# Optimization experiments

Hardware: AMD Instinct MI355X
Metric: run time of the kernel (lower is better)

Reference implementation:

```python
"""One inference step (DEPTH layers) of a hybrid causal decoder trunk serving two request groups with shared weights.

Layer l (pre-RMSNorm, plain residual adds):
  x = x + 1/2 * SwiGLU_1(RMSNorm(x))                       # macaron first half-step FFN
  h = RMSNorm(x); z = h @ w_in                              # single combined input projection
     z = [ssm_in (SSM_WIDTH) | gmlp_u (GMLP_WIDTH) | gmlp_v (GMLP_WIDTH) | gate_ssm (D_MODEL) | gate_gmlp (D_MODEL)]
  branch A: S5 diagonal complex SSM, 128 groups of 16 channels, each group drives one 64-dim complex state
            (ZOH, per-group step size), associative scan over positions, y = Re(C s) + D u, GELU, GLU -> D_MODEL
  branch B: gMLP spatial gating in causal chunks of 128 positions, 16 head groups of 128 channels,
            s = u * (tril(W_s) v + b), projected -> D_MODEL
  x = x + w_out( sigmoid(gate_ssm) * A + sigmoid(gate_gmlp) * B )
  x = x + 1/2 * SwiGLU_2(RMSNorm(x))                        # macaron second half-step FFN
Final RMSNorm.

Inputs:  x_prompt (BATCH, SEQ, D_MODEL) at positions 0..SEQ-1 (fresh sequences),
         x_sample (DEC_BATCH, DEC_SEQ, D_MODEL) at positions PAST_LEN..PAST_LEN+DEC_SEQ-1,
         state_ssm_re / state_ssm_im (DEPTH, DEC_BATCH, SSM_GROUPS, SSM_STATE): complex SSM state after PAST_LEN tokens.
Output tuple:
  y_prompt            (BATCH, SEQ, D_MODEL)
  y_sample            (DEC_BATCH, DEC_SEQ, D_MODEL)
  ssm_prompt_re/_im   (DEPTH, BATCH, SSM_GROUPS, SSM_STATE)     final SSM state of the prompt group
  ssm_sample_re/_im   (DEPTH, DEC_BATCH, SSM_GROUPS, SSM_STATE) updated SSM state of the sample group
  gmlp_v_sample       (DEPTH, DEC_BATCH, DEC_SEQ, GMLP_WIDTH)   normalised v rows opening the new 128-chunk
"""
import math
import jax, jax.numpy as jnp
from jax import lax

D_MODEL = 4096
BATCH = 4
SEQ = 2048
DEPTH = 1
DEC_BATCH = 128
DEC_SEQ = 1

SSM_WIDTH = D_MODEL // 2
SSM_GROUP = 16
SSM_GROUPS = SSM_WIDTH // SSM_GROUP
SSM_STATE = 64
GMLP_WIDTH = D_MODEL // 2
GMLP_HEAD = 128
GMLP_HEADS = GMLP_WIDTH // GMLP_HEAD
CHUNK = 128
D_FF = 11008
IN_WIDTH = SSM_WIDTH + 2 * GMLP_WIDTH + 2 * D_MODEL
EPS = 1e-6


def rmsnorm(x, g):
    xf = x.astype(jnp.float32)
    r = lax.rsqrt(jnp.mean(xf * xf, axis=-1, keepdims=True) + EPS)
    return (xf * r * g.astype(jnp.float32)).astype(x.dtype)


def swiglu(x, w_gate, w_up, w_down):
    return (jax.nn.silu(x @ w_gate) * (x @ w_up)) @ w_down


def s5_discretise(lam_re, lam_im, log_dt, b_re, b_im):
    """Zero-order hold: Abar = exp(L dt), Bbar = (Abar - 1) / L * B (complex, split re/im)."""
    lam_re = lam_re.astype(jnp.float32); lam_im = lam_im.astype(jnp.float32)
    dt = jnp.exp(log_dt.astype(jnp.float32))[:, None]
    mag = jnp.exp(dt * lam_re)
    abar_re = mag * jnp.cos(dt * lam_im)
    abar_im = mag * jnp.sin(dt * lam_im)
    nr, ni = abar_re - 1.0, abar_im
    den = lam_re * lam_re + lam_im * lam_im
    coef_re = (nr * lam_re + ni * lam_im) / den
    coef_im = (ni * lam_re - nr * lam_im) / den
    b_re = b_re.astype(jnp.float32); b_im = b_im.astype(jnp.float32)
    bbar_re = coef_re[..., None] * b_re - coef_im[..., None] * b_im
    bbar_im = coef_re[..., None] * b_im + coef_im[..., None] * b_re
    return abar_re, abar_im, bbar_re, bbar_im


def _cscan_combine(e1, e2):
    a1r, a1i, b1r, b1i = e1
    a2r, a2i, b2r, b2i = e2
    return (a1r * a2r - a1i * a2i,
            a1r * a2i + a1i * a2r,
            a2r * b1r - a2i * b1i + b2r,
            a2r * b1i + a2i * b1r + b2i)


def s5_branch(u, x0_re, x0_im, lam_re, lam_im, log_dt, b_re, b_im, c_re, c_im, d_skip, w_glu):
    """u: (B, L, SSM_WIDTH); x0: (B, G, P) state before the first position. Returns (B, L, D_MODEL), final state."""
    bsz, L, _ = u.shape
    abar_re, abar_im, bbar_re, bbar_im = s5_discretise(lam_re, lam_im, log_dt, b_re, b_im)
    ug = u.astype(jnp.float32).reshape(bsz, L, SSM_GROUPS, SSM_GROUP)
    bu_re = jnp.einsum('blgh,gph->blgp', ug, bbar_re)
    bu_im = jnp.einsum('blgh,gph->blgp', ug, bbar_im)
    x0_re = x0_re.astype(jnp.float32); x0_im = x0_im.astype(jnp.float32)
    bu_re = bu_re.at[:, 0].add(abar_re * x0_re - abar_im * x0_im)
    bu_im = bu_im.at[:, 0].add(abar_re * x0_im + abar_im * x0_re)
    a_re = jnp.broadcast_to(abar_re, bu_re.shape)
    a_im = jnp.broadcast_to(abar_im, bu_im.shape)
    _, _, s_re, s_im = lax.associative_scan(_cscan_combine, (a_re, a_im, bu_re, bu_im), axis=1)
    y = (jnp.einsum('blgp,ghp->blgh', s_re, c_re.astype(jnp.float32))
         - jnp.einsum('blgp,ghp->blgh', s_im, c_im.astype(jnp.float32))
         + d_skip.astype(jnp.float32) * ug)
    y = jax.nn.gelu(y).reshape(bsz, L, SSM_WIDTH).astype(u.dtype)
    z = y @ w_glu
    out = z[..., :D_MODEL] * jax.nn.sigmoid(z[..., D_MODEL:])
    return out, s_re[:, -1], s_im[:, -1]


def gmlp_branch(u, v, norm_v, w_s, b_s, w_gout):
    """Causal chunked spatial gating. u, v: (B, L, GMLP_WIDTH), L starts at a chunk boundary."""
    bsz, L, _ = v.shape
    v = rmsnorm(v, norm_v)
    Lp = -(-L // CHUNK) * CHUNK
    nc = Lp // CHUNK
    vp = jnp.pad(v, ((0, 0), (0, Lp - L), (0, 0))).reshape(bsz, nc, CHUNK, GMLP_HEADS, GMLP_HEAD)
    mask = jnp.tril(jnp.ones((CHUNK, CHUNK), dtype=w_s.dtype))
    ws = w_s * mask
    mixed = jnp.einsum('gts,bnsge->bntge', ws, vp) + b_s.T[:, :, None]
    mixed = mixed.reshape(bsz, Lp, GMLP_WIDTH)[:, :L]
    return (u * mixed) @ w_gout, v


def layer(x, x0_re, x0_im, prm):
    (n1, f1g, f1u, f1d, nmix, w_in, lam_re, lam_im, log_dt, b_re, b_im, c_re, c_im, d_skip, w_glu,
     gnv, w_s, b_s, w_gout, w_out, n2, f2g, f2u, f2d) = prm
    x = x + 0.5 * swiglu(rmsnorm(x, n1), f1g, f1u, f1d)
    h = rmsnorm(x, nmix)
    z = h @ w_in
    o1 = SSM_WIDTH
    o2 = o1 + GMLP_WIDTH
    o3 = o2 + GMLP_WIDTH
    o4 = o3 + D_MODEL
    ssm_in = z[..., :o1]
    gu = jax.nn.gelu(z[..., o1:o2])
    gv = jax.nn.gelu(z[..., o2:o3])
    g_ssm = jax.nn.sigmoid(z[..., o3:o4])
    g_gmlp = jax.nn.sigmoid(z[..., o4:])
    ya, s_re, s_im = s5_branch(ssm_in, x0_re, x0_im, lam_re, lam_im, log_dt, b_re, b_im,
                               c_re, c_im, d_skip, w_glu)
    yb, v_rows = gmlp_branch(gu, gv, gnv, w_s, b_s, w_gout)
    merged = g_ssm * ya + g_gmlp * yb
    x = x + merged @ w_out
    x = x + 0.5 * swiglu(rmsnorm(x, n2), f2g, f2u, f2d)
    return x, s_re, s_im, v_rows


def setup_inputs(seed: int = 0) -> dict:
    key = jax.random.key(seed)
    ks = iter(jax.random.split(key, 40))
    f32 = jnp.float32

    def nrm(shape, scale):
        return jax.random.normal(next(ks), shape, f32) * scale

    def gain(shape):
        return 1.0 + nrm(shape, 0.02)

    n_idx = jnp.arange(SSM_STATE, dtype=f32)
    lam_re = -0.5 * jnp.exp(nrm((DEPTH, SSM_GROUPS, SSM_STATE), 0.05))
    lam_im = math.pi * n_idx + nrm((DEPTH, SSM_GROUPS, SSM_STATE), 0.01)
    log_dt = jax.random.uniform(next(ks), (DEPTH, SSM_GROUPS), f32, math.log(1e-3), math.log(1e-1))
    return {
        "x_prompt": nrm((BATCH, SEQ, D_MODEL), 1.0),
        "x_sample": nrm((DEC_BATCH, DEC_SEQ, D_MODEL), 1.0),
        "state_ssm_re": nrm((DEPTH, DEC_BATCH, SSM_GROUPS, SSM_STATE), 0.3),
        "state_ssm_im": nrm((DEPTH, DEC_BATCH, SSM_GROUPS, SSM_STATE), 0.3),
        "norm_ffn1": gain((DEPTH, D_MODEL)),
        "ffn1_gate": nrm((DEPTH, D_MODEL, D_FF), D_MODEL ** -0.5),
        "ffn1_up": nrm((DEPTH, D_MODEL, D_FF), D_MODEL ** -0.5),
        "ffn1_down": nrm((DEPTH, D_FF, D_MODEL), D_FF ** -0.5),
        "norm_mix": gain((DEPTH, D_MODEL)),
        "w_in": nrm((DEPTH, D_MODEL, IN_WIDTH), D_MODEL ** -0.5),
        "ssm_lambda_re": lam_re,
        "ssm_lambda_im": lam_im,
        "ssm_log_dt": log_dt,
        "ssm_b_re": nrm((DEPTH, SSM_GROUPS, SSM_STATE, SSM_GROUP), (2 * SSM_GROUP) ** -0.5),
        "ssm_b_im": nrm((DEPTH, SSM_GROUPS, SSM_STATE, SSM_GROUP), (2 * SSM_GROUP) ** -0.5),
        "ssm_c_re": nrm((DEPTH, SSM_GROUPS, SSM_GROUP, SSM_STATE), (2 * SSM_STATE) ** -0.5),
        "ssm_c_im": nrm((DEPTH, SSM_GROUPS, SSM_GROUP, SSM_STATE), (2 * SSM_STATE) ** -0.5),
        "ssm_d": gain((DEPTH, SSM_GROUPS, SSM_GROUP)),
        "ssm_w_glu": nrm((DEPTH, SSM_WIDTH, 2 * D_MODEL), SSM_WIDTH ** -0.5),
        "gmlp_norm_v": gain((DEPTH, GMLP_WIDTH)),
        "gmlp_w_s": nrm((DEPTH, GMLP_HEADS, CHUNK, CHUNK), CHUNK ** -0.5),
        "gmlp_b_s": 1.0 + nrm((DEPTH, GMLP_HEADS, CHUNK), 0.02),
        "gmlp_w_out": nrm((DEPTH, GMLP_WIDTH, D_MODEL), GMLP_WIDTH ** -0.5),
        "w_out": nrm((DEPTH, D_MODEL, D_MODEL), D_MODEL ** -0.5),
        "norm_ffn2": gain((DEPTH, D_MODEL)),
        "ffn2_gate": nrm((DEPTH, D_MODEL, D_FF), D_MODEL ** -0.5),
        "ffn2_up": nrm((DEPTH, D_MODEL, D_FF), D_MODEL ** -0.5),
        "ffn2_down": nrm((DEPTH, D_FF, D_MODEL), D_FF ** -0.5),
        "norm_final": gain((D_MODEL,)),
    }


def reference(x_prompt, x_sample, state_ssm_re, state_ssm_im,
              norm_ffn1, ffn1_gate, ffn1_up, ffn1_down, norm_mix, w_in,
              ssm_lambda_re, ssm_lambda_im, ssm_log_dt, ssm_b_re, ssm_b_im, ssm_c_re, ssm_c_im,
              ssm_d, ssm_w_glu, gmlp_norm_v, gmlp_w_s, gmlp_b_s, gmlp_w_out, w_out,
              norm_ffn2, ffn2_gate, ffn2_up, ffn2_down, norm_final):
    yp, ys = x_prompt, x_sample
    zero_state = jnp.zeros((x_prompt.shape[0], SSM_GROUPS, SSM_STATE), jnp.float32)
    p_re, p_im, s_re, s_im, v_s = [], [], [], [], []
    for l in range(DEPTH):
        prm = (norm_ffn1[l], ffn1_gate[l], ffn1_up[l], ffn1_down[l], norm_mix[l], w_in[l],
               ssm_lambda_re[l], ssm_lambda_im[l], ssm_log_dt[l], ssm_b_re[l], ssm_b_im[l],
               ssm_c_re[l], ssm_c_im[l], ssm_d[l], ssm_w_glu[l],
               gmlp_norm_v[l], gmlp_w_s[l], gmlp_b_s[l], gmlp_w_out[l], w_out[l],
               norm_ffn2[l], ffn2_gate[l], ffn2_up[l], ffn2_down[l])
        yp, pr, pi, _ = layer(yp, zero_state, zero_state, prm)
        ys, sr, si, vr = layer(ys, state_ssm_re[l], state_ssm_im[l], prm)
        p_re.append(pr); p_im.append(pi); s_re.append(sr); s_im.append(si); v_s.append(vr)
    y_prompt = rmsnorm(yp, norm_final)
    y_sample = rmsnorm(ys, norm_final)
    return (y_prompt, y_sample, jnp.stack(p_re), jnp.stack(p_im), jnp.stack(s_re), jnp.stack(s_im), jnp.stack(v_s))
```

## Files before the change

kernel.hip:

```cpp
#include <hip/hip_runtime.h>
#include <cstdio>
#include <cstdint>

#ifndef MK_SPLIT
#define MK_SPLIT 0
#endif

namespace pg8 {
#define PG8_LAS __attribute__((address_space(3)))
typedef unsigned short bf16_t;
typedef short bf16x8 __attribute__((ext_vector_type(8)));
typedef float f32x4 __attribute__((ext_vector_type(4)));
typedef unsigned u32x4 __attribute__((ext_vector_type(4)));
typedef unsigned u32x2 __attribute__((ext_vector_type(2)));
constexpr int BM = 256, BK = 64, HALF = 128, HTB = HALF * BK * 2  , STAGE_BYTES = 8 * HTB, NXCD = 8, WGM = 4;

__host__ __device__ __forceinline__ int lds_byte(int r, int c) { const int st = (r >> 4) * 2 + (c >> 5), rr = r & 15, cc = c & 31, ob = rr * 64 + cc * 2; return st * 1024 + (ob ^ (((ob >> 9) & 1) << 5)); }
__host__ __device__ __forceinline__ void stage_rc(int b, int& R, int& C) { const int st = b / 1024, sb = b % 1024, swz = sb ^ (((sb >> 9) & 1) << 5); R = (st >> 1) * 16 + swz / 64; C = (st & 1) * 32 + (swz % 64) / 2; }
__host__ __device__ __forceinline__ int perm32(int rho) { const int n = rho >> 4, i = rho & 15; return 8 * (i >> 2) + 4 * n + (i & 3); }

struct Unit { int pm, pn, kt0, nkt, flags; };
struct Gemm { const bf16_t* A; const bf16_t* Bt; int M, N, K; };

struct StaticOrder {
// ... 27 lines not shown
};

struct SampleOrderGated : SampleOrder {
    const unsigned* ctr; unsigned nconv, base; int g0, sg; mutable unsigned seen;
    __device__ __forceinline__ void a_ready(const Unit& u) const {
        const unsigned need = base + (u.pn < g0 ? 0u : (unsigned)(1 + (u.pn - g0) / sg) * nconv);
        if (seen < need) {
            unsigned v;
            while ((v = __hip_atomic_load(ctr, __ATOMIC_RELAXED, __HIP_MEMORY_SCOPE_AGENT)) < need) __builtin_amdgcn_s_sleep(16);
            __builtin_amdgcn_fence(__ATOMIC_ACQUIRE, "workgroup");
            seen = v;
        }
    }
};

struct SampleOrderSampGate : SampleOrder {
    const unsigned* ctr; unsigned need; mutable bool open;
    __device__ __forceinline__ void a_ready(const Unit& u) const {
        if (!open && u.pm == 32) {
            while (__hip_atomic_load(ctr, __ATOMIC_RELAXED, __HIP_MEMORY_SCOPE_AGENT) < need) __builtin_amdgcn_s_sleep(16);
            __builtin_amdgcn_fence(__ATOMIC_ACQUIRE, "workgroup");
            open = true;
        }
    }
};

__device__ __forceinline__ unsigned cvt_pk_bf16(float lo, float hi) { unsigned r; asm volatile("v_cvt_pk_bf16_f32 %0, %1, %2" : "=v"(r) : "v"(lo), "v"(hi)); return r; }
__device__ __forceinline__ float bflo(unsigned w) { return __uint_as_float(w << 16); }
__device__ __forceinline__ float bfhi(unsigned w) { return __uint_as_float(w & 0xffff0000u); }
__device__ __forceinline__ float fsigmoid(float x) { return __builtin_amdgcn_rcpf(1.0f + __builtin_amdgcn_exp2f(-1.44269504089f * x)); }
__device__ __forceinline__ float fsilu(float x) { return x * fsigmoid(x); }
__device__ __forceinline__ float fgelu(float x) { const float u = x * (1.0f + 0.044715f * x * x); return x * fsigmoid(1.5957691216057308f * u); }
__device__ __forceinline__ u32x4 pack8(const f32x4 a, const f32x4 b) { u32x4 w; w.x = cvt_pk_bf16(a[0], a[1]); w.y = cvt_pk_bf16(a[2], a[3]); w.z = cvt_pk_bf16(b[0], b[1]); w.w = cvt_pk_bf16(b[2], b[3]); return w; }
__device__ __forceinline__ void unpack8(const u32x4 w, f32x4& a, f32x4& b) { a = (f32x4){bflo(w.x), bfhi(w.x), bflo(w.y), bfhi(w.y)}; b = (f32x4){bflo(w.z), bfhi(w.z), bflo(w.w), bfhi(w.w)}; }


struct EpiSwiGLU {
    static constexpr bool PERM = true, AFTER_DRAIN = false;
    bf16_t* O; int ldc;
    __device__ __forceinline__ void operator()(const f32x4 (&acc)[2][2][4][2], const Unit& u, int wr, int wc, int fr, int fq) const {
        const int row0 = u.pm * BM + wr * 64 + fr, col0 = u.pn * HALF + wc * 32 + 8 * fq; const bool half = u.flags & 1;
// ... 58 lines not shown
#pragma unroll
                for (int bj = 0; bj < 2; ++bj) { *(f32x4*)(rowp + bj * HALF) = acc[0][bj][m][0]; *(f32x4*)(rowp + bj * HALF + 4) = acc[0][bj][m][1]; } }
            return;
        }
#pragma unroll
        for (int ai = 0; ai < 2; ++ai) { if (ai == 1 && half) continue;
#pragma unroll
            for (int m = 0; m < 4; ++m) { const size_t off = (size_t)(row0 + ai * HALF + m * 16) * ldc + col0;
#pragma unroll
                for (int bj = 0; bj < 2; ++bj) { f32x4 g0, g1; unpack8(*(const u32x4*)(GG + off + bj * HALF), g0, g1);
                    *(u32x4*)(T + off + bj * HALF) = pack8(g0 * acc[ai][bj][m][0], g1 * acc[ai][bj][m][1]); } } }
    }
};
struct EpiGlu {
    static constexpr bool PERM = true, AFTER_DRAIN = false;
    const bf16_t* GS; const bf16_t* T; bf16_t* MG; int ldc; float* PARTU;
    __device__ __forceinline__ void operator()(const f32x4 (&acc)[2][2][4][2], const Unit& u, int wr, int wc, int fr, int fq) const {
        if (u.flags & 2) {
            float* base = PARTU + ((size_t)(u.flags >> 8) * HALF + wr * 64 + fr) * (2 * ldc) + u.pn * BM + wc * 32 + 8 * fq;
#pragma unroll
            for (int m = 0; m < 4; ++m) { float* rowp = base + (size_t)(m * 16) * (2 * ldc);
#pragma unroll
                for (int bj = 0; bj < 2; ++bj) { *(f32x4*)(rowp + bj * HALF) = acc[0][bj][m][0]; *(f32x4*)(rowp + bj * HALF + 4) = acc[0][bj][m][1]; } }
            return;
        }
        const int row0 = u.pm * BM + wr * 64 + fr, col0 = u.pn * HALF + wc * 32 + 8 * fq; const bool half = u.flags & 1;
#pragma unroll
        for (int ai = 0; ai < 2; ++ai) { if (ai == 1 && half) continue;
#pragma unroll
            for (int m = 0; m < 4; ++m) { const size_t off = (size_t)(row0 + ai * HALF + m * 16) * ldc + col0;
                f32x4 g0, g1, t0, t1; unpack8(*(const u32x4*)(GS + off), g0, g1);
                unpack8(*(const u32x4*)(T + off), t0, t1);
                f32x4 v0, v1;
#pragma unroll
                for (int j = 0; j < 4; ++j) { v0[j] = g0[j] * (acc[ai][0][m][0][j] * fsigmoid(acc[ai][1][m][0][j])) + t0[j]; v1[j] = g1[j] * (acc[ai][0][m][1][j] * fsigmoid(acc[ai][1][m][1][j])) + t1[j]; }
                *(u32x4*)(MG + off) = pack8(v0, v1); } }
    }
};
struct EpiRes {
    static constexpr bool PERM = true, AFTER_DRAIN = false;
    bf16_t* X; int ldc; float scale; float* PART; const float* Xp;
    __device__ __forceinline__ void operator()(const f32x4 (&acc)[2][2][4][2], const Unit& u, int wr, int wc, int fr, int fq) const {
        const int col0 = u.pn * BM + wc * 32 + 8 * fq;
        if (u.flags & 2) {
            float* base = PART + ((size_t)(u.flags >> 8) * HALF + wr * 64 + fr) * ldc + col0;
#pragma unroll
            for (int m = 0; m < 4; ++m) { float* rowp = base + (size_t)(m * 16) * ldc;
// ... 151 lines not shown
constexpr size_t WS_BB = WS_AT + 65536;
constexpr size_t WS_RS = 3 * MiB;
constexpr size_t WS_E = 4 * MiB;
constexpr size_t WS_WGU1 = 12 * MiB, WS_WD1 = 184 * MiB, WS_WIN = 270 * MiB, WS_WGLU = 382 * MiB, WS_WGOUT = 414 * MiB, WS_WOUT = 430 * MiB, WS_WGU2 = 462 * MiB, WS_WD2 = 634 * MiB;
constexpr size_t WS_XRES = 720 * MiB;
constexpr size_t WS_XSAMP = WS_XRES + (size_t)M * D * 2;
constexpr size_t WS_H = 852 * MiB;
constexpr size_t WS_ACT = 918 * MiB;
constexpr size_t WS_U = 918 * MiB, WS_GU = 951 * MiB, WS_GV = 984 * MiB, WS_GS = 1017 * MiB, WS_GG = 1083 * MiB, WS_Y = 1149 * MiB, WS_S2 = 1182 * MiB, WS_T = 1215 * MiB;
constexpr size_t WS_PART = 1281 * MiB;
constexpr int NSPLIT = 16;
constexpr size_t WS_PARTW = 1313 * MiB;
constexpr int NSPLITW = 4;
constexpr size_t WS_PARTG = 1343 * MiB;
constexpr int NSPLITG = 4;
constexpr size_t WS_PARTU = 790 * MiB;
constexpr int NSPLITU = 8;
static_assert(WS_XSAMP + (size_t)NSAMP * D * 4 <= WS_PARTU && WS_PARTU + (size_t)NSPLITU * NSAMP * 2 * D * 4 <= 852 * MiB, "ws map 5");
constexpr size_t WS_END = 1352 * MiB;
static_assert(WS_E + (size_t)NB * NCH * NGRP * NST * 8 <= WS_WGU1 && WS_WGU1 + (size_t)2 * DFF * D * 2 <= WS_WD1 && WS_WD1 + (size_t)D * DFF * 2 <= WS_WIN && WS_WIN + (size_t)INW * D * 2 <= WS_WGLU, "ws map 1");
static_assert(WS_WGLU + (size_t)2 * D * SW * 2 <= WS_WGOUT && WS_WGOUT + (size_t)D * GW * 2 <= WS_WOUT && WS_WOUT + (size_t)D * D * 2 <= WS_WGU2 && WS_WGU2 + (size_t)2 * DFF * D * 2 <= WS_WD2 && WS_WD2 + (size_t)D * DFF * 2 <= WS_XRES, "ws map 2");
static_assert(WS_XRES + (size_t)M * D * 4 <= WS_H && WS_H + (size_t)M * D * 2 <= WS_ACT && WS_ACT + (size_t)M * DFF * 2 <= WS_PART, "ws map 3");
static_assert(WS_U + (size_t)M * SW * 2 <= WS_GU && WS_GU + (size_t)M * GW * 2 <= WS_GV && WS_GV + (size_t)M * GW * 2 <= WS_GS && WS_GS + (size_t)M * D * 2 <= WS_GG && WS_GG + (size_t)M * D * 2 <= WS_Y &&
              WS_Y + (size_t)M * SW * 2 <= WS_S2 && WS_S2 + (size_t)M * GW * 2 <= WS_T && WS_T + (size_t)M * D * 2 <= WS_PART && WS_PART + (size_t)NSPLIT * NSAMP * D * 4 <= WS_PARTW && WS_PARTW + (size_t)NSPLITW * NSAMP * INW * 4 <= WS_PARTG && WS_PARTG + (size_t)NSPLITG * NSAMP * D * 4 <= WS_END, "ws map 4");
#ifndef MK_GATE_G0
#define MK_GATE_G0 7
#endif
#ifndef MK_GATE_SG
#define MK_GATE_SG 7
#endif
constexpr int GATE_G0 = MK_GATE_G0, GATE_SG = MK_GATE_SG;
constexpr int NPN1 = 2 * 11008 / 256;
constexpr int CW_GATE2 = 96;
constexpr int CW_GATE = 64;
constexpr int CW_BAR = 4096;

constexpr int RING_OFF = 0, RING_BYTES = 131072;
constexpr int LDSCTL_OFF = RING_BYTES, MISC_OFF = LDSCTL_OFF + 320;
constexpr int LDS_BYTES = 147456;
static_assert(MISC_OFF + 128 <= LDS_BYTES, "LDS map");
static_assert((CW_BAR + 3456) * 4 <= (int)CTL_ZERO_BYTES, "barrier words inside the per-call memset");

#define GAS __attribute__((address_space(1)))
#define LAS __attribute__((address_space(3)))
typedef unsigned short bf16;
typedef unsigned v4u __attribute__((ext_vector_type(4)));
typedef unsigned v2u __attribute__((ext_vector_type(2)));
typedef float f32x4 __attribute__((ext_vector_type(4)));
// ... 292 lines not shown
__device__ __forceinline__ void final_norm_phase(Frame& F, const Args& A, int nsplit, float scale) {
    (void)nsplit;
    norm_sample_row<true>(F, A.in[28], scale, nullptr, F.out);
    f32x4 gn[16]; load_gain8(A.in[28], F.lane, gn);
    for (int m = F.gw; m < NPROMPT; m += F.ngw) {
        f32x4 v[16]; load_xrow(F, m, v);
        const float r = row_rnorm(v);
#pragma unroll
        for (int j = 0; j < 8; ++j) { f32x4* o = (f32x4*)(F.out + (size_t)m * D + 8 * (64 * j + F.lane)); o[0] = v[2 * j] * r * gn[2 * j]; o[1] = v[2 * j + 1] * r * gn[2 * j + 1]; }
    }
}

#define MFMA_PIN(a, b) do { __builtin_amdgcn_sched_barrier(0); asm volatile("" :: "v"(a), "v"(b)); } while (0)
#define MFMA_SETTLE() do { __builtin_amdgcn_sched_barrier(0); asm volatile("s_nop 15"); __builtin_amdgcn_sched_barrier(0); } while (0)
constexpr int BUP = 132, SSM_BU_BYTES = 16 * BUP * 4, SSM_LDS_W = SSM_BU_BYTES + 4352;
__device__ __forceinline__ void ssm_load_bfrag(Frame& F, int g, int lane, bf16x8 (&bf)[8]) {
    const int q = lane >> 4, hs = (q & 1) * 8; const bool lo = q >= 2;
#pragma unroll
    for (int cb = 0; cb < 8; ++cb) { const int col = 16 * cb + (lane & 15), p = col & 63, im = col >> 6;
        const float* src = (const float*)(F.ws + WS_BB) + (size_t)(g * NST + p) * 32 + im * 16 + hs;
        const f32x4 x0 = *(const f32x4*)src, x1 = *(const f32x4*)(src + 4);
        float v[8] = {x0.x, x0.y, x0.z, x0.w, x1.x, x1.y, x1.z, x1.w};
        unsigned w[4];
#pragma unroll
        for (int j = 0; j < 4; ++j) { const unsigned hi = cvt_pk_bf16(v[2 * j], v[2 * j + 1]);
            const unsigned l2 = cvt_pk_bf16(v[2 * j] - bflo(hi), v[2 * j + 1] - bfhi(hi)); w[j] = lo ? l2 : hi; }
        v4u ww = (v4u){w[0], w[1], w[2], w[3]}; bf[cb] = __builtin_bit_cast(bf16x8, ww); }
}
__device__ __forceinline__ bf16x8 ssm_load_afrag(const bf16* U, int row0, int g, int lane) {
    return *(const bf16x8*)(U + (size_t)(row0 + (lane & 15)) * SW + g * GCH + 8 * ((lane >> 4) & 1));
}
__device__ __forceinline__ void ssm_bu16(const bf16x8 afr, const bf16x8 (&bf)[8], LAS float* bubuf, int lane) {
    LAS float* wp = bubuf + (4 * (lane >> 4)) * BUP + (lane & 15);
    f32x4 d[8];
#pragma unroll
    for (int cb = 0; cb < 8; ++cb) { d[cb] = __builtin_amdgcn_mfma_f32_16x16x32_bf16(afr, bf[cb], (f32x4){0.f, 0.f, 0.f, 0.f}, 0, 0, 0); MFMA_PIN(afr, bf[cb]); }
// ... 15 lines not shown
#pragma unroll
    for (int q = 0; q < 4; ++q) { const f32x4 u = up[q];
        r0 = fmaf(u.x, bbr[4 * q + 0], r0); r1 = fmaf(u.y, bbr[4 * q + 1], r1); r0 = fmaf(u.z, bbr[4 * q + 2], r0); r1 = fmaf(u.w, bbr[4 * q + 3], r1);
        i0 = fmaf(u.x, bbi[4 * q + 0], i0); i1 = fmaf(u.y, bbi[4 * q + 1], i1); i0 = fmaf(u.z, bbi[4 * q + 2], i0); i1 = fmaf(u.w, bbi[4 * q + 3], i1); }
    bur = r0 + r1; bui = i0 + i1;
}
__device__ __forceinline__ void ssm_load_bb(Frame& F, int g, int lane, float (&bbr)[16], float (&bbi)[16]) {
    const f32x4* p = (const f32x4*)((const float*)(F.ws + WS_BB) + (size_t)(g * NST + lane) * 32);
#pragma unroll
    for (int q = 0; q < 4; ++q) { const f32x4 a = p[q], b = p[4 + q]; bbr[4 * q] = a.x; bbr[4 * q + 1] = a.y; bbr[4 * q + 2] = a.z; bbr[4 * q + 3] = a.w; bbi[4 * q] = b.x; bbi[4 * q + 1] = b.y; bbi[4 * q + 2] = b.z; bbi[4 * q + 3] = b.w; }
}
__device__ __forceinline__ void p5_phase(Frame& F) {
    LAS float* bubuf = (LAS float*)(F.lds + RING_OFF + F.wave * SSM_LDS_W);
    const bf16* U = (const bf16*)(F.ws + WS_U);
    const int g = F.gw & (NGRP - 1);
    bf16x8 bf[8]; ssm_load_bfrag(F, g, F.lane, bf);
    const f32x2 ab = ((const f32x2*)(F.ws + WS_ABAR))[g * NST + F.lane];
    bf16x8 nfr[4];
    { const int bc = F.gw >> 7, r0 = (bc / NCH) * SEQ + (bc % NCH) * TCH;
#pragma unroll
      for (int sub = 0; sub < 4; ++sub) nfr[sub] = ssm_load_afrag(U, r0 + 16 * sub, g, F.lane); }
    for (int it = F.gw; it < NB * NCH * NGRP; it += F.ngw) {
        bf16x8 afr[4];
#pragma unroll
        for (int sub = 0; sub < 4; ++sub) afr[sub] = nfr[sub];
        if (it + F.ngw < NB * NCH * NGRP) { const int bc = (it + F.ngw) >> 7, r0 = (bc / NCH) * SEQ + (bc % NCH) * TCH;
#pragma unroll
            for (int sub = 0; sub < 4; ++sub) nfr[sub] = ssm_load_afrag(U, r0 + 16 * sub, g, F.lane); }
        float sr = 0.f, si = 0.f;
#pragma unroll
        for (int sub = 0; sub < 4; ++sub) {
            ssm_bu16(afr[sub], bf, bubuf, F.lane);
#pragma unroll
            for (int tt = 0; tt < 16; ++tt) { const float bur = bubuf[tt * BUP + F.lane], bui = bubuf[tt * BUP + 64 + F.lane];
                const float nr = fmaf(ab.x, sr, fmaf(-ab.y, si, bur)), ni = fmaf(ab.x, si, fmaf(ab.y, sr, bui)); sr = nr; si = ni; }
            LDS_WAIT(); asm volatile("" ::: "memory");
// ... 36 lines not shown
    }
}
__device__ __forceinline__ void ssm_out16(const LAS bf16* sbuf, const float (&uv)[4], const bf16x8 (&cf)[4], float dskip, bf16* Yrow0  , int lane) {
    f32x4 acc = (f32x4){0.f, 0.f, 0.f, 0.f};
    const LAS bf16* ap = sbuf + (lane & 15) * 136 + 8 * (lane >> 4);
    bf16x8 a[4];
#pragma unroll
    for (int kk = 0; kk < 4; ++kk) a[kk] = *(const LAS bf16x8*)(ap + 32 * kk);
#pragma unroll
    for (int kk = 0; kk < 4; ++kk) { acc = __builtin_amdgcn_mfma_f32_16x16x32_bf16(a[kk], cf[kk], acc, 0, 0, 0); MFMA_PIN(a[kk], cf[kk]); }
    MFMA_SETTLE();
    const int h = lane & 15, tq = 4 * (lane >> 4);
#pragma unroll
    for (int r = 0; r < 4; ++r) { const float y = acc[r] + dskip * uv[r]; Yrow0[(size_t)(tq + r) * SW + h] = (bf16)(cvt_pk_bf16(fgelu(y), 0.f) & 0xffffu); }
}
__device__ __forceinline__ void ssm_load_c(Frame& F, const Args& A, int g, int lane, bf16x8 (&cf)[4], float& dskip) {
    const int h = lane & 15, kq = 8 * (lane >> 4);
#pragma unroll
    for (int kk = 0; kk < 4; ++kk) { const int k0 = 32 * kk + kq; const float* src = (k0 < 64 ? A.in[15] : A.in[16]) + ((size_t)(g * GCH + h) * NST + (k0 & 63)); const float sg = k0 < 64 ? 1.f : -1.f;
        const f32x4 a = *(const f32x4*)src, b = *(const f32x4*)(src + 4);
        const unsigned w0 = cvt_pk_bf16(sg * a.x, sg * a.y), w1 = cvt_pk_bf16(sg * a.z, sg * a.w), w2 = cvt_pk_bf16(sg * b.x, sg * b.y), w3 = cvt_pk_bf16(sg * b.z, sg * b.w);
        v4u w = (v4u){w0, w1, w2, w3}; cf[kk] = __builtin_bit_cast(bf16x8, w); }
    dskip = A.in[17][g * GCH + h];
}
__device__ __forceinline__ void ssm_put_s(LAS bf16* sbuf, int tt, int lane, float sr, float si) {
    const unsigned w = cvt_pk_bf16(sr, si); sbuf[tt * 136 + lane] = (bf16)(w & 0xffffu); sbuf[tt * 136 + 64 + lane] = (bf16)(w >> 16);
}
__device__ __forceinline__ void p6_ssm(Frame& F, const Args& A) {
    LAS float* bubuf = (LAS float*)(F.lds + RING_OFF + F.wave * SSM_LDS_W);
    LAS bf16* sbuf = (LAS bf16*)(F.lds + RING_OFF + F.wave * SSM_LDS_W + SSM_BU_BYTES);
    const bf16* U = (const bf16*)(F.ws + WS_U); bf16* Y = (bf16*)(F.ws + WS_Y);
    const int g = F.gw & (NGRP - 1);
    const f32x2 ab = ((const f32x2*)(F.ws + WS_ABAR))[g * NST + F.lane];
    bf16x8 cf[4]; float dskip; ssm_load_c(F, A, g, F.lane, cf, dskip);
    const f32x2 aT = ((const f32x2*)(F.ws + WS_AT))[g * NST + F.lane];
    {
    bf16x8 bf[8]; ssm_load_bfrag(F, g, F.lane, bf);
    bf16x8 nfr[4]; unsigned short nur[4][4];
#define P6_ITEM_R0(itv) ({ const int _bc = (itv) >> 7, _b = _bc / NCH, _ci = _bc % NCH; _b * SEQ + ((_b & 1) ? _ci : NCH - 1 - _ci) * TCH; })
#define P6_LOAD(r0v) do { _Pragma("unroll") for (int sub = 0; sub < 4; ++sub) { nfr[sub] = ssm_load_afrag(U, (r0v) + 16 * sub, g, F.lane); \
        _Pragma("unroll") for (int r = 0; r < 4; ++r) nur[sub][r] = U[(size_t)((r0v) + 16 * sub + 4 * (F.lane >> 4) + r) * SW + g * GCH + (F.lane & 15)]; } } while (0)
    { const int r0n = P6_ITEM_R0(F.gw); P6_LOAD(r0n); }
    for (int it = F.gw; it < NB * NCH * NGRP; it += F.ngw) {
        const int bc = it >> 7, b = bc / NCH, cidx = bc % NCH, c = (b & 1) ? cidx : NCH - 1 - cidx, r0 = b * SEQ + c * TCH;
        bf16x8 afr[4]; unsigned short ur[4][4];
#pragma unroll
        for (int sub = 0; sub < 4; ++sub) { afr[sub] = nfr[sub];
#pragma unroll
            for (int r = 0; r < 4; ++r) ur[sub][r] = nur[sub][r]; }
        if (it + F.ngw < NB * NCH * NGRP) { const int r0n = P6_ITEM_R0(it + F.ngw); P6_LOAD(r0n); }
        float sr = 0.f, si = 0.f;
        { const f32x2* E = (const f32x2*)(F.ws + WS_E) + ((size_t)(b * NCH) * NGRP + g) * NST + F.lane;
          for (int c0 = 0; c0 < c; c0 += 8) {
              f32x2 e[8];
#pragma unroll
              for (int k = 0; k < 8; ++k) e[k] = (c0 + k < c) ? E[(size_t)(c0 + k) * NGRP * NST] : (f32x2){0.f, 0.f};
#pragma unroll
// ... 88 lines not shown
    if ((F.gw & 15) == 0) { const int i = F.gw >> 4;
        const int R = NPROMPT + i; const float rs = RS[R];
#pragma unroll
        for (int j = 0; j < 4; ++j) { const int e8 = (j * 64 + lane) * 8, g = e8 >> 7;
            const v4u raw = *(const v4u*)(GVp + (size_t)R * GW + e8), gur = *(const v4u*)(GUp + (size_t)R * GW + e8);
            const f32x4 g0 = *(const f32x4*)(gnv + e8), g1 = *(const f32x4*)(gnv + e8 + 4);
            const f32x4 v0 = (f32x4){bflo(raw.x) * rs * g0.x, bfhi(raw.x) * rs * g0.y, bflo(raw.y) * rs * g0.z, bfhi(raw.y) * rs * g0.w};
            const f32x4 v1 = (f32x4){bflo(raw.z) * rs * g1.x, bfhi(raw.z) * rs * g1.y, bflo(raw.w) * rs * g1.z, bfhi(raw.w) * rs * g1.w};
            *(f32x4*)(F.out + O_V + (size_t)i * GW + e8) = v0; *(f32x4*)(F.out + O_V + (size_t)i * GW + e8 + 4) = v1;
            const float w00 = Wsp[(size_t)g * CHUNK * CHUNK], b0 = bsp[g * CHUNK];
            f32x4 u0, u1; pg8::unpack8(gur, u0, u1);
            *(v4u*)(S2 + (size_t)R * GW + e8) = pg8::pack8(u0 * (v0 * w00 + b0), u1 * (v1 * w00 + b0)); }
    }
}

__device__ __forceinline__ void glu_sample_finish(Frame& F) {
    if ((int)blockIdx.x < NSAMP) {
        const int i = blockIdx.x, c = 8 * F.tid, pn = c >> 7, cc = c & 127; const size_t R = NPROMPT + i;
        const float* pu = (const float*)(F.ws + WS_PARTU) + (size_t)i * (2 * D) + 256 * pn + cc;
        f32x4 a0 = (f32x4){0.f, 0.f, 0.f, 0.f}, a1 = a0, b0 = a0, b1 = a0, t0 = a0, t1 = a0;
#pragma unroll
        for (int ks = 0; ks < NSPLITU; ++ks) { const float* q = pu + (size_t)ks * NSAMP * 2 * D;
            a0 = a0 + *(const f32x4*)q; a1 = a1 + *(const f32x4*)(q + 4); b0 = b0 + *(const f32x4*)(q + 128); b1 = b1 + *(const f32x4*)(q + 132); }
        const float* pg = (const float*)(F.ws + WS_PARTG) + (size_t)i * D + c;
#pragma unroll
        for (int ks = 0; ks < NSPLITG; ++ks) { t0 = t0 + *(const f32x4*)(pg + (size_t)ks * NSAMP * D); t1 = t1 + *(const f32x4*)(pg + (size_t)ks * NSAMP * D + 4); }
        f32x4 g0, g1, q0, q1;
        pg8::unpack8(*(const v4u*)((const bf16*)(F.ws + WS_GS) + R * D + c), g0, g1); pg8::unpack8(*(const v4u*)((const bf16*)(F.ws + WS_GG) + R * D + c), q0, q1);
        f32x4 v0, v1;
#pragma unroll
        for (int j = 0; j < 4; ++j) { v0[j] = g0[j] * (a0[j] * pg8::fsigmoid(b0[j])) + q0[j] * t0[j]; v1[j] = g1[j] * (a1[j] * pg8::fsigmoid(b1[j])) + q1[j] * t1[j]; }
        *(v4u*)((bf16*)(F.ws + WS_H) + R * D + c) = pg8::pack8(v0, v1);
        __syncthreads();
        if (F.tid == 0) { __threadfence(); __hip_atomic_fetch_add((unsigned*)(F.ws + WS_CTL) + CW_GATE2, 1u, __ATOMIC_RELEASE, __HIP_MEMORY_SCOPE_AGENT); }
    }
}

__global__ void __launch_bounds__(NWAVES * 64, 2) mk_fwd(Args args) {
    extern __shared__ __attribute__((aligned(16))) unsigned char lds[];
    Frame F;
    F.lds = (LAS unsigned char*)lds;
    volatile LAS unsigned* MISC = (volatile LAS unsigned*)(F.lds + MISC_OFF);
    F.tid = threadIdx.x; F.lane = F.tid & 63; F.wave = __builtin_amdgcn_readfirstlane(F.tid >> 6);
    F.gw = blockIdx.x * NWAVES + F.wave; F.ngw = gridDim.x * NWAVES;
    F.ws = args.ws; F.out = args.out;
    gu32* ctl = (gu32*)(args.ws + WS_CTL);
    for (int u = F.tid; u < (LDS_BYTES - LDSCTL_OFF) / 4; u += NWAVES * 64) ((LAS unsigned*)(F.lds + LDSCTL_OFF))[u] = 0u;
    __syncthreads();
    XcdBarrier bar; bar.bar = (unsigned*)(ctl + CW_BAR); bar.x = 0; bar.st = nullptr;
    if (!MK_SPLIT) bar = xcd_barrier_post((unsigned*)(ctl + CW_BAR), MISC + 8);
#define GRID_BAR() do { if (!MK_SPLIT) xcd_barrier(bar); } while (0)
    const int lo = args.ph_lo, hi = args.ph_hi, G = gridDim.x, bx = blockIdx.x;
// ... 30 lines not shown
        pg8::Gemm g{Hb, (const bf16*)(args.ws + WS_WIN), M, INW, D}; pg8::SampleOrder S; S.init(INW, D, NG4, bx, NSPLITW);
        pg8::EpiWin E{(bf16*)(args.ws + WS_U), (WS_GU - WS_U) / 2, (WS_GV - WS_U) / 2, (WS_GS - WS_U) / 2, (WS_GG - WS_U) / 2, (float*)(args.ws + WS_PARTW)};
        pg8::gemm_phase<pg8::EpiWin, pg8::SampleOrder, PG8_ALIGN, PG8_SP2>(F.lds + RING_OFF, g, S, E);
        } else convert_beside_win(F, args, (bx - NG4) * NWAVES + F.wave, (G - NG4) * NWAVES);
        if (BOTH(4)) GRID_BAR();
    }
    if (IN(5)) _Pragma("unroll") for (int rep = 0; rep < NREP(5); ++rep) { p5_phase(F); if (BOTH(5)) GRID_BAR(); }
    if (IN(6)) _Pragma("unroll") for (int rep = 0; rep < NREP(6); ++rep) { p6_gmlp(F, args); p6_ssm(F, args); if (BOTH(6)) GRID_BAR(); }
    if (IN(7)) _Pragma("unroll") for (int rep = 0; rep < NREP(7); ++rep) {
        pg8::Gemm g{(const bf16*)(args.ws + WS_S2), (const bf16*)(args.ws + WS_WGOUT), M, D, GW}; pg8::SampleOrder S; S.init(D, GW, G, bx, NSPLITG);
        pg8::EpiGout E{(const bf16*)(args.ws + WS_GG), (bf16*)(args.ws + WS_T), D, (float*)(args.ws + WS_PARTG)};
        pg8::gemm_phase<pg8::EpiGout, pg8::SampleOrder, PG8_ALIGN, PG8_SP2>(F.lds + RING_OFF, g, S, E);
        if (BOTH(7)) GRID_BAR();
    }
    if (IN(8)) _Pragma("unroll") for (int rep = 0; rep < NREP(8); ++rep) {
        pg8::Gemm g{(const bf16*)(args.ws + WS_Y), (const bf16*)(args.ws + WS_WGLU), M, 2 * D, SW}; pg8::SampleOrder S; S.init(2 * D, SW, G, bx, NSPLITU);
        pg8::EpiGlu E{(const bf16*)(args.ws + WS_GS), (const bf16*)(args.ws + WS_T), Hb, D, (float*)(args.ws + WS_PARTU)};
        pg8::gemm_phase<pg8::EpiGlu, pg8::SampleOrder, PG8_ALIGN, PG8_SP2>(F.lds + RING_OFF, g, S, E);
        if (BOTH(8)) GRID_BAR();
    }
    if (IN(9)) _Pragma("unroll") for (int rep = 0; rep < NREP(9); ++rep) {
        glu_sample_finish(F);
        pg8::Gemm g{Hb, (const bf16*)(args.ws + WS_WOUT), M, D, D}; pg8::SampleOrderSampGate S; S.init(D, D, G, bx, NSPLIT);
        S.ctr = (const unsigned*)(args.ws + WS_CTL) + CW_GATE2; S.need = (unsigned)NSAMP * (rep + 1); S.open = false;
        pg8::EpiRes E{XR, D, rep == 0 ? 1.0f : 0.0f, (float*)(args.ws + WS_PART), nullptr};
        pg8::gemm_phase<pg8::EpiRes, pg8::SampleOrderSampGate, PG8_ALIGN, PG8_SP2>(F.lds + RING_OFF, g, S, E);
        if (BOTH(9)) GRID_BAR();
    }
    if (IN(10)) _Pragma("unroll") for (int rep = 0; rep < NREP(10); ++rep) { norm_phase(F, args.in[24], rep == 0 ? NSPLIT : 0, 1.0f, nullptr); if (BOTH(10)) GRID_BAR(); }
    if (IN(11)) _Pragma("unroll") for (int rep = 0; rep < NREP(11); ++rep) {
        if (bx < NG11) {
        pg8::Gemm g{Hb, (const bf16*)(args.ws + WS_WGU2), M, 2 * DFF, D}; pg8::SampleOrder S; S.init(2 * DFF, D, NG11, bx, 1);
        pg8::EpiSwiGLU E{ACT, DFF};
        pg8::gemm_phase<pg8::EpiSwiGLU, pg8::SampleOrder, PG8_ALIGN, PG8_SP2>(F.lds + RING_OFF, g, S, E);
        } else convert_beside_ffn2(F, args, (bx - NG11) * NWAVES + F.wave, (G - NG11) * NWAVES);
        if (BOTH(11)) GRID_BAR();
    }
    if (IN(12)) _Pragma("unroll") for (int rep = 0; rep < NREP(12); ++rep) {
        pg8::Gemm g{ACT, (const bf16*)(args.ws + WS_WD2), M, D, DFF}; pg8::SampleOrder S; S.init(D, DFF, G, bx, NSPLIT);
        pg8::EpiRes E{XR, D, rep == 0 ? 0.5f : 0.0f, (float*)(args.ws + WS_PART), nullptr};
        pg8::gemm_phase<pg8::EpiRes, pg8::SampleOrder, PG8_ALIGN, PG8_SP2>(F.lds + RING_OFF, g, S, E);
// ... 36 lines not shown
```

Baseline: 5.592 ms.

## Drop split-K for GLU sample tile and fold gate-out partials into epilogue

The GLU projection phase no longer splits K for the sample tile. Its epilogue now sums the gMLP-out split-K partials and applies the gate directly for sample rows. This removes the separate glu_sample_finish pass, its atomic counter gate and the gated order in the next GEMM. The cost is that the sample tile's GLU GEMM runs its full K on one workgroup. The SSM phases also split the B/C fragment loads from their bf16 conversion so the loads are issued earlier, and the gating constants for an earlier phase are retuned.

```diff
diff --git a/kernel.hip b/kernel.hip
--- a/kernel.hip
+++ b/kernel.hip
@@ -65,17 +65,6 @@
     }
 };
 
-struct SampleOrderSampGate : SampleOrder {
-    const unsigned* ctr; unsigned need; mutable bool open;
-    __device__ __forceinline__ void a_ready(const Unit& u) const {
-        if (!open && u.pm == 32) {
-            while (__hip_atomic_load(ctr, __ATOMIC_RELAXED, __HIP_MEMORY_SCOPE_AGENT) < need) __builtin_amdgcn_s_sleep(16);
-            __builtin_amdgcn_fence(__ATOMIC_ACQUIRE, "workgroup");
-            open = true;
-        }
-    }
-};
-
 __device__ __forceinline__ unsigned cvt_pk_bf16(float lo, float hi) { unsigned r; asm volatile("v_cvt_pk_bf16_f32 %0, %1, %2" : "=v"(r) : "v"(lo), "v"(hi)); return r; }
 __device__ __forceinline__ float bflo(unsigned w) { return __uint_as_float(w << 16); }
 __device__ __forceinline__ float bfhi(unsigned w) { return __uint_as_float(w & 0xffff0000u); }
@@ -164,23 +153,19 @@
 };
 struct EpiGlu {
     static constexpr bool PERM = true, AFTER_DRAIN = false;
-    const bf16_t* GS; const bf16_t* T; bf16_t* MG; int ldc; float* PARTU;
+    const bf16_t* GS; const bf16_t* T; bf16_t* MG; int ldc; const bf16_t* GG; const float* PARTG;
     __device__ __forceinline__ void operator()(const f32x4 (&acc)[2][2][4][2], const Unit& u, int wr, int wc, int fr, int fq) const {
-        if (u.flags & 2) {
-            float* base = PARTU + ((size_t)(u.flags >> 8) * HALF + wr * 64 + fr) * (2 * ldc) + u.pn * BM + wc * 32 + 8 * fq;
-#pragma unroll
-            for (int m = 0; m < 4; ++m) { float* rowp = base + (size_t)(m * 16) * (2 * ldc);
-#pragma unroll
-                for (int bj = 0; bj < 2; ++bj) { *(f32x4*)(rowp + bj * HALF) = acc[0][bj][m][0]; *(f32x4*)(rowp + bj * HALF + 4) = acc[0][bj][m][1]; } }
-            return;
-        }
-        const int row0 = u.pm * BM + wr * 64 + fr, col0 = u.pn * HALF + wc * 32 + 8 * fq; const bool half = u.flags & 1;
+        const int row0 = u.pm * BM + wr * 64 + fr, col0 = u.pn * HALF + wc * 32 + 8 * fq; const bool half = u.flags & 1, samp = u.pm == 32;
 #pragma unroll
         for (int ai = 0; ai < 2; ++ai) { if (ai == 1 && half) continue;
 #pragma unroll
             for (int m = 0; m < 4; ++m) { const size_t off = (size_t)(row0 + ai * HALF + m * 16) * ldc + col0;
                 f32x4 g0, g1, t0, t1; unpack8(*(const u32x4*)(GS + off), g0, g1);
-                unpack8(*(const u32x4*)(T + off), t0, t1);
+                if (samp) { const float* pp = PARTG + (size_t)(wr * 64 + fr + m * 16) * ldc + col0; f32x4 s0 = (f32x4){0.f, 0.f, 0.f, 0.f}, s1 = s0;
+#pragma unroll
+                    for (int ks = 0; ks < 4; ++ks) { s0 = s0 + *(const f32x4*)(pp + (size_t)ks * HALF * ldc); s1 = s1 + *(const f32x4*)(pp + (size_t)ks * HALF * ldc + 4); }
+                    f32x4 q0, q1; unpack8(*(const u32x4*)(GG + off), q0, q1); t0 = q0 * s0; t1 = q1 * s1; }
+                else unpack8(*(const u32x4*)(T + off), t0, t1);
                 f32x4 v0, v1;
 #pragma unroll
                 for (int j = 0; j < 4; ++j) { v0[j] = g0[j] * (acc[ai][0][m][0][j] * fsigmoid(acc[ai][1][m][0][j])) + t0[j]; v1[j] = g1[j] * (acc[ai][0][m][1][j] * fsigmoid(acc[ai][1][m][1][j])) + t1[j]; }
@@ -362,9 +347,6 @@
 constexpr int NSPLITW = 4;
 constexpr size_t WS_PARTG = 1343 * MiB;
 constexpr int NSPLITG = 4;
-constexpr size_t WS_PARTU = 790 * MiB;
-constexpr int NSPLITU = 8;
-static_assert(WS_XSAMP + (size_t)NSAMP * D * 4 <= WS_PARTU && WS_PARTU + (size_t)NSPLITU * NSAMP * 2 * D * 4 <= 852 * MiB, "ws map 5");
 constexpr size_t WS_END = 1352 * MiB;
 static_assert(WS_E + (size_t)NB * NCH * NGRP * NST * 8 <= WS_WGU1 && WS_WGU1 + (size_t)2 * DFF * D * 2 <= WS_WD1 && WS_WD1 + (size_t)D * DFF * 2 <= WS_WIN && WS_WIN + (size_t)INW * D * 2 <= WS_WGLU, "ws map 1");
 static_assert(WS_WGLU + (size_t)2 * D * SW * 2 <= WS_WGOUT && WS_WGOUT + (size_t)D * GW * 2 <= WS_WOUT && WS_WOUT + (size_t)D * D * 2 <= WS_WGU2 && WS_WGU2 + (size_t)2 * DFF * D * 2 <= WS_WD2 && WS_WD2 + (size_t)D * DFF * 2 <= WS_XRES, "ws map 2");
@@ -372,14 +354,13 @@
 static_assert(WS_U + (size_t)M * SW * 2 <= WS_GU && WS_GU + (size_t)M * GW * 2 <= WS_GV && WS_GV + (size_t)M * GW * 2 <= WS_GS && WS_GS + (size_t)M * D * 2 <= WS_GG && WS_GG + (size_t)M * D * 2 <= WS_Y &&
               WS_Y + (size_t)M * SW * 2 <= WS_S2 && WS_S2 + (size_t)M * GW * 2 <= WS_T && WS_T + (size_t)M * D * 2 <= WS_PART && WS_PART + (size_t)NSPLIT * NSAMP * D * 4 <= WS_PARTW && WS_PARTW + (size_t)NSPLITW * NSAMP * INW * 4 <= WS_PARTG && WS_PARTG + (size_t)NSPLITG * NSAMP * D * 4 <= WS_END, "ws map 4");
 #ifndef MK_GATE_G0
-#define MK_GATE_G0 7
+#define MK_GATE_G0 14
 #endif
 #ifndef MK_GATE_SG
-#define MK_GATE_SG 7
+#define MK_GATE_SG 12
 #endif
 constexpr int GATE_G0 = MK_GATE_G0, GATE_SG = MK_GATE_SG;
 constexpr int NPN1 = 2 * 11008 / 256;
-constexpr int CW_GATE2 = 96;
 constexpr int CW_GATE = 64;
 constexpr int CW_BAR = 4096;
 
@@ -702,12 +683,17 @@
 #define MFMA_PIN(a, b) do { __builtin_amdgcn_sched_barrier(0); asm volatile("" :: "v"(a), "v"(b)); } while (0)
 #define MFMA_SETTLE() do { __builtin_amdgcn_sched_barrier(0); asm volatile("s_nop 15"); __builtin_amdgcn_sched_barrier(0); } while (0)
 constexpr int BUP = 132, SSM_BU_BYTES = 16 * BUP * 4, SSM_LDS_W = SSM_BU_BYTES + 4352;
-__device__ __forceinline__ void ssm_load_bfrag(Frame& F, int g, int lane, bf16x8 (&bf)[8]) {
-    const int q = lane >> 4, hs = (q & 1) * 8; const bool lo = q >= 2;
+__device__ __forceinline__ void ssm_bfrag_raw(Frame& F, int g, int lane, f32x4 (&x)[8][2]) {
+    const int hs = ((lane >> 4) & 1) * 8;
 #pragma unroll
     for (int cb = 0; cb < 8; ++cb) { const int col = 16 * cb + (lane & 15), p = col & 63, im = col >> 6;
         const float* src = (const float*)(F.ws + WS_BB) + (size_t)(g * NST + p) * 32 + im * 16 + hs;
-        const f32x4 x0 = *(const f32x4*)src, x1 = *(const f32x4*)(src + 4);
+        x[cb][0] = *(const f32x4*)src; x[cb][1] = *(const f32x4*)(src + 4); }
+}
+__device__ __forceinline__ void ssm_bfrag_cvt(int lane, const f32x4 (&x)[8][2], bf16x8 (&bf)[8]) {
+    const bool lo = (lane >> 4) >= 2;
+#pragma unroll
+    for (int cb = 0; cb < 8; ++cb) { const f32x4 x0 = x[cb][0], x1 = x[cb][1];
         float v[8] = {x0.x, x0.y, x0.z, x0.w, x1.x, x1.y, x1.z, x1.w};
         unsigned w[4];
 #pragma unroll
@@ -753,12 +739,13 @@
     LAS float* bubuf = (LAS float*)(F.lds + RING_OFF + F.wave * SSM_LDS_W);
     const bf16* U = (const bf16*)(F.ws + WS_U);
     const int g = F.gw & (NGRP - 1);
-    bf16x8 bf[8]; ssm_load_bfrag(F, g, F.lane, bf);
+    f32x4 braw[8][2]; ssm_bfrag_raw(F, g, F.lane, braw);
     const f32x2 ab = ((const f32x2*)(F.ws + WS_ABAR))[g * NST + F.lane];
     bf16x8 nfr[4];
     { const int bc = F.gw >> 7, r0 = (bc / NCH) * SEQ + (bc % NCH) * TCH;
 #pragma unroll
       for (int sub = 0; sub < 4; ++sub) nfr[sub] = ssm_load_afrag(U, r0 + 16 * sub, g, F.lane); }
+    bf16x8 bf[8]; ssm_bfrag_cvt(F.lane, braw, bf);
     for (int it = F.gw; it < NB * NCH * NGRP; it += F.ngw) {
         bf16x8 afr[4];
 #pragma unroll
@@ -825,14 +812,19 @@
 #pragma unroll
     for (int r = 0; r < 4; ++r) { const float y = acc[r] + dskip * uv[r]; Yrow0[(size_t)(tq + r) * SW + h] = (bf16)(cvt_pk_bf16(fgelu(y), 0.f) & 0xffffu); }
 }
-__device__ __forceinline__ void ssm_load_c(Frame& F, const Args& A, int g, int lane, bf16x8 (&cf)[4], float& dskip) {
+__device__ __forceinline__ void ssm_c_raw(const Args& A, int g, int lane, f32x4 (&y)[4][2], float& dskip) {
     const int h = lane & 15, kq = 8 * (lane >> 4);
 #pragma unroll
-    for (int kk = 0; kk < 4; ++kk) { const int k0 = 32 * kk + kq; const float* src = (k0 < 64 ? A.in[15] : A.in[16]) + ((size_t)(g * GCH + h) * NST + (k0 & 63)); const float sg = k0 < 64 ? 1.f : -1.f;
-        const f32x4 a = *(const f32x4*)src, b = *(const f32x4*)(src + 4);
+    for (int kk = 0; kk < 4; ++kk) { const int k0 = 32 * kk + kq; const float* src = (k0 < 64 ? A.in[15] : A.in[16]) + ((size_t)(g * GCH + h) * NST + (k0 & 63));
+        y[kk][0] = *(const f32x4*)src; y[kk][1] = *(const f32x4*)(src + 4); }
+    dskip = A.in[17][g * GCH + h];
+}
+__device__ __forceinline__ void ssm_c_cvt(int lane, const f32x4 (&y)[4][2], bf16x8 (&cf)[4]) {
+    const int kq = 8 * (lane >> 4);
+#pragma unroll
+    for (int kk = 0; kk < 4; ++kk) { const int k0 = 32 * kk + kq; const float sg = k0 < 64 ? 1.f : -1.f; const f32x4 a = y[kk][0], b = y[kk][1];
         const unsigned w0 = cvt_pk_bf16(sg * a.x, sg * a.y), w1 = cvt_pk_bf16(sg * a.z, sg * a.w), w2 = cvt_pk_bf16(sg * b.x, sg * b.y), w3 = cvt_pk_bf16(sg * b.z, sg * b.w);
         v4u w = (v4u){w0, w1, w2, w3}; cf[kk] = __builtin_bit_cast(bf16x8, w); }
-    dskip = A.in[17][g * GCH + h];
 }
 __device__ __forceinline__ void ssm_put_s(LAS bf16* sbuf, int tt, int lane, float sr, float si) {
     const unsigned w = cvt_pk_bf16(sr, si); sbuf[tt * 136 + lane] = (bf16)(w & 0xffffu); sbuf[tt * 136 + 64 + lane] = (bf16)(w >> 16);
@@ -843,15 +835,17 @@
     const bf16* U = (const bf16*)(F.ws + WS_U); bf16* Y = (bf16*)(F.ws + WS_Y);
     const int g = F.gw & (NGRP - 1);
     const f32x2 ab = ((const f32x2*)(F.ws + WS_ABAR))[g * NST + F.lane];
-    bf16x8 cf[4]; float dskip; ssm_load_c(F, A, g, F.lane, cf, dskip);
+    f32x4 craw[4][2]; float dskip; ssm_c_raw(A, g, F.lane, craw, dskip);
     const f32x2 aT = ((const f32x2*)(F.ws + WS_AT))[g * NST + F.lane];
+    f32x4 braw[8][2]; ssm_bfrag_raw(F, g, F.lane, braw);
+    bf16x8 cf[4]; bf16x8 bf[8];
     {
-    bf16x8 bf[8]; ssm_load_bfrag(F, g, F.lane, bf);
     bf16x8 nfr[4]; unsigned short nur[4][4];
 #define P6_ITEM_R0(itv) ({ const int _bc = (itv) >> 7, _b = _bc / NCH, _ci = _bc % NCH; _b * SEQ + ((_b & 1) ? _ci : NCH - 1 - _ci) * TCH; })
 #define P6_LOAD(r0v) do { _Pragma("unroll") for (int sub = 0; sub < 4; ++sub) { nfr[sub] = ssm_load_afrag(U, (r0v) + 16 * sub, g, F.lane); \
         _Pragma("unroll") for (int r = 0; r < 4; ++r) nur[sub][r] = U[(size_t)((r0v) + 16 * sub + 4 * (F.lane >> 4) + r) * SW + g * GCH + (F.lane & 15)]; } } while (0)
     { const int r0n = P6_ITEM_R0(F.gw); P6_LOAD(r0n); }
+    ssm_c_cvt(F.lane, craw, cf); ssm_bfrag_cvt(F.lane, braw, bf);
     for (int it = F.gw; it < NB * NCH * NGRP; it += F.ngw) {
         const int bc = it >> 7, b = bc / NCH, cidx = bc % NCH, c = (b & 1) ? cidx : NCH - 1 - cidx, r0 = b * SEQ + c * TCH;
         bf16x8 afr[4]; unsigned short ur[4][4];
@@ -970,28 +964,6 @@
     }
 }
 
-__device__ __forceinline__ void glu_sample_finish(Frame& F) {
-    if ((int)blockIdx.x < NSAMP) {
-        const int i = blockIdx.x, c = 8 * F.tid, pn = c >> 7, cc = c & 127; const size_t R = NPROMPT + i;
-        const float* pu = (const float*)(F.ws + WS_PARTU) + (size_t)i * (2 * D) + 256 * pn + cc;
-        f32x4 a0 = (f32x4){0.f, 0.f, 0.f, 0.f}, a1 = a0, b0 = a0, b1 = a0, t0 = a0, t1 = a0;
-#pragma unroll
-        for (int ks = 0; ks < NSPLITU; ++ks) { const float* q = pu + (size_t)ks * NSAMP * 2 * D;
-            a0 = a0 + *(const f32x4*)q; a1 = a1 + *(const f32x4*)(q + 4); b0 = b0 + *(const f32x4*)(q + 128); b1 = b1 + *(const f32x4*)(q + 132); }
-        const float* pg = (const float*)(F.ws + WS_PARTG) + (size_t)i * D + c;
-#pragma unroll
-        for (int ks = 0; ks < NSPLITG; ++ks) { t0 = t0 + *(const f32x4*)(pg + (size_t)ks * NSAMP * D); t1 = t1 + *(const f32x4*)(pg + (size_t)ks * NSAMP * D + 4); }
-        f32x4 g0, g1, q0, q1;
-        pg8::unpack8(*(const v4u*)((const bf16*)(F.ws + WS_GS) + R * D + c), g0, g1); pg8::unpack8(*(const v4u*)((const bf16*)(F.ws + WS_GG) + R * D + c), q0, q1);
-        f32x4 v0, v1;
-#pragma unroll
-        for (int j = 0; j < 4; ++j) { v0[j] = g0[j] * (a0[j] * pg8::fsigmoid(b0[j])) + q0[j] * t0[j]; v1[j] = g1[j] * (a1[j] * pg8::fsigmoid(b1[j])) + q1[j] * t1[j]; }
-        *(v4u*)((bf16*)(F.ws + WS_H) + R * D + c) = pg8::pack8(v0, v1);
-        __syncthreads();
-        if (F.tid == 0) { __threadfence(); __hip_atomic_fetch_add((unsigned*)(F.ws + WS_CTL) + CW_GATE2, 1u, __ATOMIC_RELEASE, __HIP_MEMORY_SCOPE_AGENT); }
-    }
-}
-
 __global__ void __launch_bounds__(NWAVES * 64, 2) mk_fwd(Args args) {
     extern __shared__ __attribute__((aligned(16))) unsigned char lds[];
     Frame F;
@@ -1052,17 +1024,15 @@
         if (BOTH(7)) GRID_BAR();
     }
     if (IN(8)) _Pragma("unroll") for (int rep = 0; rep < NREP(8); ++rep) {
-        pg8::Gemm g{(const bf16*)(args.ws + WS_Y), (const bf16*)(args.ws + WS_WGLU), M, 2 * D, SW}; pg8::SampleOrder S; S.init(2 * D, SW, G, bx, NSPLITU);
-        pg8::EpiGlu E{(const bf16*)(args.ws + WS_GS), (const bf16*)(args.ws + WS_T), Hb, D, (float*)(args.ws + WS_PARTU)};
+        pg8::Gemm g{(const bf16*)(args.ws + WS_Y), (const bf16*)(args.ws + WS_WGLU), M, 2 * D, SW}; pg8::SampleOrder S; S.init(2 * D, SW, G, bx, 1);
+        pg8::EpiGlu E{(const bf16*)(args.ws + WS_GS), (const bf16*)(args.ws + WS_T), Hb, D, (const bf16*)(args.ws + WS_GG), (const float*)(args.ws + WS_PARTG)};
         pg8::gemm_phase<pg8::EpiGlu, pg8::SampleOrder, PG8_ALIGN, PG8_SP2>(F.lds + RING_OFF, g, S, E);
         if (BOTH(8)) GRID_BAR();
     }
     if (IN(9)) _Pragma("unroll") for (int rep = 0; rep < NREP(9); ++rep) {
-        glu_sample_finish(F);
-        pg8::Gemm g{Hb, (const bf16*)(args.ws + WS_WOUT), M, D, D}; pg8::SampleOrderSampGate S; S.init(D, D, G, bx, NSPLIT);
-        S.ctr = (const unsigned*)(args.ws + WS_CTL) + CW_GATE2; S.need = (unsigned)NSAMP * (rep + 1); S.open = false;
+        pg8::Gemm g{Hb, (const bf16*)(args.ws + WS_WOUT), M, D, D}; pg8::SampleOrder S; S.init(D, D, G, bx, NSPLIT);
         pg8::EpiRes E{XR, D, rep == 0 ? 1.0f : 0.0f, (float*)(args.ws + WS_PART), nullptr};
-        pg8::gemm_phase<pg8::EpiRes, pg8::SampleOrderSampGate, PG8_ALIGN, PG8_SP2>(F.lds + RING_OFF, g, S, E);
+        pg8::gemm_phase<pg8::EpiRes, pg8::SampleOrder, PG8_ALIGN, PG8_SP2>(F.lds + RING_OFF, g, S, E);
         if (BOTH(9)) GRID_BAR();
     }
     if (IN(10)) _Pragma("unroll") for (int rep = 0; rep < NREP(10); ++rep) { norm_phase(F, args.in[24], rep == 0 ? NSPLIT : 0, 1.0f, nullptr); if (BOTH(10)) GRID_BAR(); }
```

Result: no change. 5.585 ms (median of 3 runs) (-0.1%).
